# Kernel optimization log

Measured on AMD Instinct MI355X. Metric: run time of the kernel, lower is better.

Reference implementation:

```python
"""Hymba-style parallel hybrid decoder layer: RG-LRU head group + RetNet retention head group.

Inputs:  x (BATCH, SEQ, D_MODEL) float32 plus per-layer parameters (stacked over DEPTH).
Output:  (BATCH, SEQ, D_MODEL) = final RMSNorm of the residual stream after DEPTH layers.

Per layer:
  u = RMSNorm(h)
  [lru_x | lru_gate | q | k | v | ret_gate] = u @ W_in          (one combined projection)
  group A (RG-LRU):   causal depthwise conv(4) -> RG-LRU scan -> * gelu(lru_gate)
  group B (retention): rotary q,k -> chunkwise multi-scale retention -> per-head GroupNorm -> * swish(ret_gate)
  h = h + concat(A, B) @ W_out                                   (one output projection)
  h = h + SwiGLU(RMSNorm(h))
"""
import jax, jax.numpy as jnp
from jax import lax

D_MODEL = 2048
BATCH = 1
SEQ = 8192
DEPTH = 1

D_MIX = D_MODEL
D_LRU = D_MIX // 2
D_RET = D_MIX - D_LRU
LRU_BLOCKS = 8
LRU_BLOCK_W = D_LRU // LRU_BLOCKS
CONV_W = 4
LRU_C = 8.0
RET_HEADS = 8
RET_HD = D_RET // RET_HEADS
CHUNK = 128
ROPE_BASE = 10000.0
D_FF = ((8 * D_MODEL + 3 * 256 - 1) // (3 * 256)) * 256
EPS = 1e-6
SPLITS = (D_LRU, 2 * D_LRU, 2 * D_LRU + D_RET, 2 * D_LRU + 2 * D_RET, 2 * D_LRU + 3 * D_RET)
D_IN = 2 * D_LRU + 4 * D_RET


def rmsnorm(x, w):
    xf = x.astype(jnp.float32)
    y = xf * lax.rsqrt(jnp.mean(xf * xf, axis=-1, keepdims=True) + EPS)
    return (y * w.astype(jnp.float32)).astype(x.dtype)


def causal_depthwise_conv(x, w, b):
    S = x.shape[1]
    xp = jnp.pad(x, ((0, 0), (CONV_W - 1, 0), (0, 0)))
    y = b
    for tap in range(CONV_W):
        y = y + xp[:, tap:tap + S, :] * w[tap]
    return y


def rg_lru(u, wa, ba, wx, bx, lam):
    B, S, _ = u.shape
    uf = u.astype(jnp.float32)
    ub = uf.reshape(B, S, LRU_BLOCKS, LRU_BLOCK_W)
    r = jax.nn.sigmoid(jnp.einsum('bsnc,ncd->bsnd', ub, wa.astype(jnp.float32)).reshape(B, S, D_LRU) + ba)
    i = jax.nn.sigmoid(jnp.einsum('bsnc,ncd->bsnd', ub, wx.astype(jnp.float32)).reshape(B, S, D_LRU) + bx)
    log_a = LRU_C * r * jax.nn.log_sigmoid(lam.astype(jnp.float32))
    a = jnp.exp(log_a)
    b = jnp.sqrt(-jnp.expm1(2.0 * log_a)) * (i * uf)

    def combine(left, right):
        a1, b1 = left
        a2, b2 = right
        return a1 * a2, a2 * b1 + b2

    _, h = lax.associative_scan(combine, (a, b), axis=1)
    return h.astype(u.dtype)


def rope(t, cos, sin):
    half = t.shape[-1] // 2
    t1, t2 = t[..., :half], t[..., half:]
    c = cos[None, :, None, :]
    s = sin[None, :, None, :]
    return jnp.concatenate([t1 * c - t2 * s, t1 * s + t2 * c], axis=-1)


def retention(q, k, v, g, gn_w):
    B, S, _ = q.shape
    H, Dh, C = RET_HEADS, RET_HD, CHUNK
    N = S // C
    f32 = jnp.float32
    pos = jnp.arange(S, dtype=f32)
    inv_freq = ROPE_BASE ** (-jnp.arange(0, Dh, 2, dtype=f32) / Dh)
    ang = pos[:, None] * inv_freq[None, :]
    cos, sin = jnp.cos(ang), jnp.sin(ang)
    qh = rope(q.astype(f32).reshape(B, S, H, Dh), cos, sin)
    kh = rope(k.astype(f32).reshape(B, S, H, Dh), cos, sin) * (Dh ** -0.5)
    vh = v.astype(f32).reshape(B, S, H, Dh)
    qc = qh.reshape(B, N, C, H, Dh)
    kc = kh.reshape(B, N, C, H, Dh)
    vc = vh.reshape(B, N, C, H, Dh)

    log_gamma = jnp.log1p(-jnp.exp2(-5.0 - jnp.arange(H, dtype=f32)))
    idx = jnp.arange(C)
    diff = idx[:, None] - idx[None, :]
    causal = diff >= 0
    decay = jnp.where(causal[None], jnp.exp(log_gamma[:, None, None] * jnp.where(causal, diff, 0)[None].astype(f32)), 0.0)

    scores = jnp.einsum('bnqhd,bnkhd->bnhqk', qc, kc) * decay[None, None]
    inner = jnp.einsum('bnhqk,bnkhe->bnqhe', scores, vc)

    zeta = jnp.exp(log_gamma[None, :] * (C - 1 - idx).astype(f32)[:, None])
    kv = jnp.einsum('bnkhd,bnkhe->bnhde', kc * zeta[:, :, None], vc)
    chunk_decay = jnp.exp(log_gamma * C)[:, None, None]

    def step(R, kv_n):
        return R * chunk_decay + kv_n, R

    _, R_prev = lax.scan(step, jnp.zeros((B, H, Dh, Dh), f32), jnp.moveaxis(kv, 1, 0))
    R_prev = jnp.moveaxis(R_prev, 0, 1)

    xi = jnp.exp(log_gamma[None, :] * (idx + 1).astype(f32)[:, None])
    cross = jnp.einsum('bnqhd,bnhde->bnqhe', qc * xi[:, :, None], R_prev)
    o = (inner + cross).reshape(B, S, H, Dh)

    mu = jnp.mean(o, axis=-1, keepdims=True)
    var = jnp.mean(jnp.square(o - mu), axis=-1, keepdims=True)
    on = ((o - mu) * lax.rsqrt(var + EPS)).reshape(B, S, D_RET) * gn_w.astype(f32)
    return (jax.nn.silu(g.astype(f32)) * on).astype(q.dtype)


def setup_inputs(seed: int = 0) -> dict:
    key = jax.random.key(seed)
    ks = jax.random.split(key, 20)
    f32 = jnp.float32

    def nrm(k, shape, scale):
        return jax.random.normal(k, shape, f32) * scale

    u = jax.random.uniform(ks[8], (DEPTH, D_LRU), f32, 0.9, 0.999)
    s = u ** (1.0 / LRU_C)
    lru_lambda = jnp.log(s) - jnp.log1p(-s)
    return {
        "x": nrm(ks[0], (BATCH, SEQ, D_MODEL), 1.0),
        "ln1_w": 1.0 + nrm(ks[1], (DEPTH, D_MODEL), 0.02),
        "w_in": nrm(ks[2], (DEPTH, D_MODEL, D_IN), D_MODEL ** -0.5),
        "conv_w": nrm(ks[3], (DEPTH, CONV_W, D_LRU), CONV_W ** -0.5),
        "conv_b": nrm(ks[4], (DEPTH, D_LRU), 0.01),
        "gate_a_w": nrm(ks[5], (DEPTH, LRU_BLOCKS, LRU_BLOCK_W, LRU_BLOCK_W), LRU_BLOCK_W ** -0.5),
        "gate_a_b": nrm(ks[6], (DEPTH, D_LRU), 0.01),
        "gate_x_w": nrm(ks[7], (DEPTH, LRU_BLOCKS, LRU_BLOCK_W, LRU_BLOCK_W), LRU_BLOCK_W ** -0.5),
        "gate_x_b": nrm(ks[9], (DEPTH, D_LRU), 0.01),
        "lru_lambda": lru_lambda,
        "ret_gn_w": 1.0 + nrm(ks[10], (DEPTH, D_RET), 0.02),
        "w_out": nrm(ks[11], (DEPTH, D_MIX, D_MODEL), D_MIX ** -0.5),
        "ln2_w": 1.0 + nrm(ks[12], (DEPTH, D_MODEL), 0.02),
        "w_ffn_gate": nrm(ks[13], (DEPTH, D_MODEL, D_FF), D_MODEL ** -0.5),
        "w_ffn_up": nrm(ks[14], (DEPTH, D_MODEL, D_FF), D_MODEL ** -0.5),
        "w_ffn_down": nrm(ks[15], (DEPTH, D_FF, D_MODEL), D_FF ** -0.5),
        "final_norm_w": 1.0 + nrm(ks[16], (D_MODEL,), 0.02),
    }


def reference(x, ln1_w, w_in, conv_w, conv_b, gate_a_w, gate_a_b, gate_x_w, gate_x_b,
              lru_lambda, ret_gn_w, w_out, ln2_w, w_ffn_gate, w_ffn_up, w_ffn_down, final_norm_w):
    h = x
    for l in range(DEPTH):
        u = rmsnorm(h, ln1_w[l])
        proj = jnp.einsum('bsd,de->bse', u, w_in[l])
        lru_x, lru_g, q, k, v, ret_g = jnp.split(proj, SPLITS, axis=-1)
        lru_x = causal_depthwise_conv(lru_x, conv_w[l], conv_b[l])
        y_lru = rg_lru(lru_x, gate_a_w[l], gate_a_b[l], gate_x_w[l], gate_x_b[l], lru_lambda[l])
        y_lru = y_lru * jax.nn.gelu(lru_g)
        y_ret = retention(q, k, v, ret_g, ret_gn_w[l])
        y = jnp.concatenate([y_lru, y_ret], axis=-1)
        h = h + jnp.einsum('bse,ed->bsd', y, w_out[l])
        u = rmsnorm(h, ln2_w[l])
        ff = jax.nn.silu(jnp.einsum('bsd,df->bsf', u, w_ffn_gate[l])) * jnp.einsum('bsd,df->bsf', u, w_ffn_up[l])
        h = h + jnp.einsum('bsf,fd->bsd', ff, w_ffn_down[l])
    return rmsnorm(h, final_norm_w)
```

## Files before the change

kernel.hip:

```cpp
#include <hip/hip_runtime.h>
#include <hip/hip_cooperative_groups.h>
#include <cstdio>
#include <cstdint>
namespace cg = cooperative_groups;

#ifndef REP_MASK
#define REP_MASK 0
#endif
#ifndef MK_ONE_LAUNCH
#define MK_ONE_LAUNCH 1
#endif

#define LAS __attribute__((address_space(3)))
typedef unsigned short bf16_t;
typedef short bf16x8 __attribute__((ext_vector_type(8)));
typedef float f32x4 __attribute__((ext_vector_type(4)));
typedef float f32x2 __attribute__((ext_vector_type(2)));
typedef unsigned u32x4 __attribute__((ext_vector_type(4)));
typedef unsigned u32x2 __attribute__((ext_vector_type(2)));

constexpr int S_ = 8192, D_ = 2048, DIN = 6144, DLRU = 1024, DRET = 1024, DFF = 5632, NGU = 2 * DFF;
constexpr int NWAVES = 8, NTHR = 512;
constexpr float EPS = 1e-6f;
constexpr int LCH = 64;
// ... 306 lines not shown
__device__ __forceinline__ void xcd_barrier_complete(unsigned* bar, unsigned x, unsigned& nloc, unsigned& nx) {
    const unsigned G = gridDim.x * gridDim.y * gridDim.z;
    unsigned sum, cnt, mine, sp = 0u;
    for (;;) {
        sum = 0u; cnt = 0u; mine = 0u;
#pragma unroll
        for (unsigned j = 0; j < 16; ++j) { const unsigned c = xb_ld(&bar[XB_XCNT(j)]); sum += c; cnt += (c > 0u) ? 1u : 0u; mine = (j == x) ? c : mine; }
        if (sum == G) break;
        __builtin_amdgcn_s_sleep(1);
        if ((++sp & 255u) == 0u) { if (xb_ld(&bar[XB_TMO])) break; if (sp > XB_SPIN_CAP) { atomicAdd(&bar[XB_TMO], 1u); break; } }
    }
    nloc = mine > 0u ? mine : 1u; nx = cnt > 0u ? cnt : 1u;
}
__device__ __forceinline__ void xcd_barrier(const XcdBarrier& b) {
    asm volatile("s_waitcnt vmcnt(0)" ::: "memory");
    __syncthreads();
    if (threadIdx.x == 0) {
        unsigned* bar = b.bar;
        __builtin_amdgcn_s_waitcnt(0);
        unsigned nloc = b.st[0], nx = b.st[1];
        if (nloc == 0u) { xcd_barrier_complete(bar, b.x, nloc, nx); b.st[0] = nloc; b.st[1] = nx; }
        const unsigned old = xb_add(&bar[XB_XSUB(b.x)], 1u);
        const unsigned gen = old / nloc;
        if (old + 1u == (gen + 1u) * nloc) {
            __builtin_amdgcn_fence(__ATOMIC_RELEASE, "agent");
            asm volatile("s_waitcnt vmcnt(0)" ::: "memory");
            const unsigned og = xb_add(&bar[XB_TOP], 1u);
            const unsigned tg = og / nx;
            if (og + 1u == (tg + 1u) * nx) xb_add(&bar[XB_TOPGEN], 1u);
            else XB_SPIN(xb_ld(&bar[XB_TOPGEN]) == tg, bar);
            __builtin_amdgcn_fence(__ATOMIC_ACQUIRE, "agent");
            xb_add(&bar[XB_XGEN(b.x)], 1u);
            asm volatile("s_waitcnt vmcnt(0)" ::: "memory");
        } else {
            XB_SPIN(xb_ld(&bar[XB_XGEN(b.x)]) == gen, bar);
            __builtin_amdgcn_fence(__ATOMIC_ACQUIRE, "agent");
            asm volatile("s_waitcnt vmcnt(0)" ::: "memory");
        }
    }
    __syncthreads();
}

struct Args { const float* in[17]; float* out; unsigned char* ws; int ph_lo, ph_hi; };
struct Ctx {
    LAS unsigned char* lds; int tid, lane, wave, G, bid;
    const float *x, *ln1, *w_in, *conv_w, *conv_b, *ga_w, *ga_b, *gx_w, *gx_b, *lam, *gn_w, *w_out, *ln2, *w_g, *w_u, *w_d, *fnw;
    float* out; unsigned char* ws;
};

struct TDesc { const float* W; bf16_t* WT; const float* ks; int K, N, mode, item; };
__device__ __forceinline__ void t_load(const TDesc& d, int lane, float (&v)[32], f32x4& s0, f32x4& s1) {
    const int nblk = d.N >> 5, kb = d.item / nblk, nb = d.item - kb * nblk, k0 = 64 * kb, n0 = 32 * nb;
    const float* p = d.W + (size_t)(k0 + (lane >> 5)) * d.N + n0 + (lane & 31);
    const size_t rs2 = (size_t)2 * d.N;
#pragma unroll
    for (int i = 0; i < 32; ++i) v[i] = p[i * rs2];
    s0 = (f32x4){1.f, 1.f, 1.f, 1.f}; s1 = s0;
    if (d.ks) { const float* kp = d.ks + k0 + 8 * (lane & 7); s0 = *(const f32x4*)kp; s1 = *(const f32x4*)(kp + 4); }
}
__device__ __forceinline__ void t_store(const TDesc& d, int lane, const float (&v)[32], const f32x4 s0, const f32x4 s1, LAS float* scr) {
    const int nblk = d.N >> 5, kb = d.item / nblk, nb = d.item - kb * nblk, k0 = 64 * kb, n0 = 32 * nb;
#pragma unroll
    for (int i = 0; i < 32; ++i) { const int kk = 2 * i + (lane >> 5); scr[kk * 33 + (lane & 31)] = v[i]; }
    asm volatile("s_waitcnt lgkmcnt(0)" ::: "memory");
    const int c = lane & 7;
#pragma unroll
    for (int j = 0; j < 4; ++j) { const int n = (lane >> 3) + 8 * j; const LAS float* s = scr + (8 * c) * 33 + n;
        u32x4 o; o.x = pk2(s[0 * 33] * s0[0], s[1 * 33] * s0[1]); o.y = pk2(s[2 * 33] * s0[2], s[3 * 33] * s0[3]); o.z = pk2(s[4 * 33] * s1[0], s[5 * 33] * s1[1]); o.w = pk2(s[6 * 33] * s1[2], s[7 * 33] * s1[3]);
        const int ng = n0 + n;
        int drow = ng;
        if (d.mode == 1) drow = (ng >> 7) * 256 + (ng & 127);
        else if (d.mode == 2) drow = (ng >> 7) * 256 + 128 + (ng & 127);
        *(u32x4*)(d.WT + (size_t)drow * d.K + k0 + 8 * c) = o; }
    asm volatile("s_waitcnt lgkmcnt(0)" ::: "memory");
}
__device__ __forceinline__ bool p0_desc(const Ctx& F, int part, int it, TDesc& d) {
    constexpr int I_IN = (D_ / 64) * (DIN / 32), I_OUT = (D_ / 64) * (D_ / 32), I_G = (D_ / 64) * (DFF / 32), I_D = (DFF / 64) * (D_ / 32), I_LG = 8 * 2 * 4;
    d.ks = nullptr; d.mode = 0;
    if (part == 0) {
        if (it >= I_IN + 2 * I_LG) return false;
        int r = it;
        if (r < I_IN) { d.W = F.w_in; d.WT = (bf16_t*)(F.ws + WS_WIN); d.ks = F.ln1; d.K = D_; d.N = DIN; d.item = r; return true; } r -= I_IN;
        const bool isx = r >= I_LG; if (isx) r -= I_LG;
        const int blk = r >> 3;
        d.W = (isx ? F.gx_w : F.ga_w) + (size_t)blk * 16384; d.WT = (bf16_t*)(F.ws + (isx ? WS_GXT : WS_GAT)) + (size_t)blk * 16384; d.K = 128; d.N = 128; d.item = r & 7; return true;
    } else if (part == 1) {
        if (it >= I_OUT + 2 * I_G) return false;
        int r = it;
        if (r < I_OUT) { d.W = F.w_out; d.WT = (bf16_t*)(F.ws + WS_WOUT); d.K = D_; d.N = D_; d.item = r; return true; } r -= I_OUT;
        const bool isu = r >= I_G; if (isu) r -= I_G;
        d.W = isu ? F.w_u : F.w_g; d.WT = (bf16_t*)(F.ws + WS_WGU); d.ks = F.ln2; d.K = D_; d.N = DFF; d.mode = isu ? 2 : 1; d.item = r; return true;
    }
    if (it >= I_D) return false;
    d.W = F.w_d; d.WT = (bf16_t*)(F.ws + WS_WD); d.K = DFF; d.N = D_; d.item = it; return true;
}
__device__ __forceinline__ void x_load(const Ctx& F, int m, f32x4 (&v)[8]) {
    const f32x4* xr = (const f32x4*)(F.x + (size_t)m * D_) + F.lane;
#pragma unroll
    for (int j = 0; j < 8; ++j) v[j] = xr[64 * j];
}
__device__ __forceinline__ void x_store(const Ctx& F, int m, const f32x4 (&v)[8]) {
    float s = 0.f;
#pragma unroll
    for (int j = 0; j < 8; ++j) s += (v[j][0] * v[j][0] + v[j][1] * v[j][1]) + (v[j][2] * v[j][2] + v[j][3] * v[j][3]);
    s = wave_sum(s);
    if (F.lane == 0) ((float*)(F.ws + WS_RSTD1))[m] = 1.0f / sqrtf(s * (1.0f / D_) + EPS);
    u32x2* o8 = (u32x2*)((bf16_t*)F.out + (size_t)m * D_) + F.lane;
#pragma unroll
    for (int j = 0; j < 8; ++j) { u32x2 w; w.x = pk2(v[j][0], v[j][1]); w.y = pk2(v[j][2], v[j][3]); o8[64 * j] = w; }
}
__device__ __forceinline__ void p0_prologue(Ctx& F, int part, int gw, int NGW) {
    LAS float* scr = (LAS float*)(F.lds + F.wave * 8704);
    {
        TDesc dA, dB; float vA[32], vB[32]; f32x4 a0, a1, b0, b1;
        int it = gw;
        bool hA = p0_desc(F, part, it, dA);
        if (hA) t_load(dA, F.lane, vA, a0, a1);
        while (hA) {
            const bool hB = p0_desc(F, part, it + NGW, dB);
            if (hB) t_load(dB, F.lane, vB, b0, b1);
            t_store(dA, F.lane, vA, a0, a1, scr);
            if (!hB) break;
            hA = p0_desc(F, part, it + 2 * NGW, dA);
            if (hA) t_load(dA, F.lane, vA, a0, a1);
            t_store(dB, F.lane, vB, b0, b1, scr);
            it += 2 * NGW;
        }
    }
    if (part != 0) return;
    {
        f32x4 vA[8], vB[8];
        int m = gw;
        if (m < S_) x_load(F, m, vA);
        while (m < S_) {
            const int mb = m + NGW;
            if (mb < S_) x_load(F, mb, vB);
            x_store(F, m, vA);
            if (mb >= S_) break;
            m = mb + NGW;
            if (m < S_) x_load(F, m, vA);
            x_store(F, mb, vB);
        }
    }
}

template <bool FINAL>
__device__ __forceinline__ void p2_lru(Ctx& F, int cpart, int cbase, int cstep, int cslots) {
    const bf16_t* proj = (const bf16_t*)(F.ws + WS_PROJ);
    const bf16_t* GaT = (const bf16_t*)(F.ws + WS_GAT); const bf16_t* GxT = (const bf16_t*)(F.ws + WS_GXT);
    float* Atot = (float*)(F.ws + WS_ATOT); float* Hend = (float*)(F.ws + WS_HEND);
    const float* carry = (const float*)(F.ws + WS_CARRY); bf16_t* Y = (bf16_t*)(F.ws + WS_Y);
    LAS float* XC = (LAS float*)F.lds;
    LAS float* HB = (LAS float*)(F.lds + 33792);
    const int w = F.wave, lane = F.lane, r16 = lane & 15, g4 = lane >> 4;
    int curn = -1; bf16x8 Ba[4], Bx[4]; float bar = 0.f, bxr = 0.f, kch = 0.f;
    float cw0[4] = {0.f, 0.f, 0.f, 0.f}, cw1[4] = {0.f, 0.f, 0.f, 0.f}; f32x2 cb = (f32x2){0.f, 0.f};
    unsigned xn[11];
    { const int it0 = F.bid; const int n0 = it0 & 7, tb = (it0 >> 3) * LCH + w * 8 - 3;
#pragma unroll
      for (int i = 0; i < 11; ++i) { const int t = tb + i; xn[i] = 0u; if (it0 < NLCH * 8 && t >= 0) xn[i] = *(const unsigned*)(proj + (size_t)t * DIN + n0 * 128 + 2 * lane); } }
    LAS float* cscr = (LAS float*)(F.lds + 69632 + w * 8704);
    int slot = 0;
    for (int it = F.bid; it < NLCH * 8; it += F.G, ++slot) {
        const int n = it & 7, chunk = it >> 3, t0 = chunk * LCH;
        const int chl = 16 * w + r16, ch = n * 128 + chl;
        TDesc cd; float cv[32]; f32x4 cs0, cs1;
        const bool hc = (slot < cslots) && p0_desc(F, cpart, cbase + slot * cstep, cd);
        if (n != curn) { curn = n;
#pragma unroll
            for (int kk = 0; kk < 4; ++kk) { Ba[kk] = *(const bf16x8*)(GaT + ((size_t)n * 128 + chl) * 128 + 32 * kk + 8 * g4); Bx[kk] = *(const bf16x8*)(GxT + ((size_t)n * 128 + chl) * 128 + 32 * kk + 8 * g4); }
            bar = F.ga_b[ch]; bxr = F.gx_b[ch];
            const float lm = F.lam[ch]; const float logsig = -log1pf(expf(-lm));
            kch = 8.0f * logsig;
#pragma unroll
            for (int k = 0; k < 4; ++k) { const f32x2 c2 = *(const f32x2*)(F.conv_w + k * DLRU + n * 128 + 2 * lane); cw0[k] = c2[0]; cw1[k] = c2[1]; }
            cb = *(const f32x2*)(F.conv_b + n * 128 + 2 * lane);
        }
        const int etok = F.tid >> 3, ec16 = (F.tid & 7) * 16;
        u32x4 gq0 = (u32x4){0u, 0u, 0u, 0u}, gq1 = gq0; float Hc = 0.f;
        if constexpr (FINAL) { const bf16_t* gp = proj + (size_t)(t0 + etok) * DIN + DLRU + n * 128 + ec16; gq0 = *(const u32x4*)gp; gq1 = *(const u32x4*)(gp + 8); Hc = carry[chunk * DLRU + ch]; }
        { const int cp = lane, tg = w;
          float xw0[11], xw1[11];
#pragma unroll
          for (int i = 0; i < 11; ++i) { xw0[i] = bf_lo(xn[i]); xw1[i] = bf_hi(xn[i]); }
#pragma unroll
          for (int j = 0; j < 8; ++j) { float y0 = cb[0], y1 = cb[1];
#pragma unroll
              for (int k = 0; k < 4; ++k) { y0 += cw0[k] * xw0[j + k]; y1 += cw1[k] * xw1[j + k]; }
              *(LAS f32x2*)(XC + (tg * 8 + j) * 132 + 2 * cp) = (f32x2){y0, y1}; }
        }
        __syncthreads();
        { const int itn = it + F.G; const int nn = itn & 7, tb = (itn >> 3) * LCH + w * 8 - 3;
          if (itn < NLCH * 8) {
#pragma unroll
            for (int i = 0; i < 11; ++i) xn[i] = *(const unsigned*)(proj + (size_t)(tb + i) * DIN + nn * 128 + 2 * lane); } }
        if (hc) t_load(cd, lane, cv, cs0, cs1);
        float Pc = 1.f;
#pragma unroll
        for (int m = 0; m < 4; ++m) {
            f32x4 ar = (f32x4){0.f, 0.f, 0.f, 0.f}, ax = (f32x4){0.f, 0.f, 0.f, 0.f};
#pragma unroll
            for (int kk = 0; kk < 4; ++kk) { const LAS float* xr = XC + (16 * m + r16) * 132 + 32 * kk + 8 * g4;
                const f32x4 x0 = *(const LAS f32x4*)xr, x1 = *(const LAS f32x4*)(xr + 4);
                u32x4 pw; pw.x = pk2(x0[0], x0[1]); pw.y = pk2(x0[2], x0[3]); pw.z = pk2(x1[0], x1[1]); pw.w = pk2(x1[2], x1[3]);
                const bf16x8 af = __builtin_bit_cast(bf16x8, pw);
                ar = __builtin_amdgcn_mfma_f32_16x16x32_bf16(af, Ba[kk], ar, 0, 0, 0);
                ax = __builtin_amdgcn_mfma_f32_16x16x32_bf16(af, Bx[kk], ax, 0, 0, 0); }
            float P[4], H[4];
#pragma unroll
            for (int jj = 0; jj < 4; ++jj) { const int tok = 16 * m + 4 * g4 + jj;
                const float xc = XC[tok * 132 + chl];
                const float r = sigm(ar[jj] + bar), ig = sigm(ax[jj] + bxr);
                const float la = kch * r;
                const float a = __builtin_amdgcn_exp2f(la * 1.4426950408889634f);
                const float z = 2.0f * la;
                const float om = z > -4e-3f ? -z * (1.f + z * (0.5f + z * (1.f / 6.f))) : __builtin_fmaf(-a, a, 1.0f);
                const float b = __builtin_amdgcn_sqrtf(fmaxf(om, 0.f)) * (ig * xc);
                if (jj == 0) { P[0] = a; H[0] = b; } else { P[jj] = a * P[jj - 1]; H[jj] = a * H[jj - 1] + b; } }
            float Pt = P[3], Ht = H[3];
            float Pq = __shfl_up(Pt, 16), Hq = __shfl_up(Ht, 16); if (g4 >= 1) { Ht = Pt * Hq + Ht; Pt = Pt * Pq; }
            Pq = __shfl_up(Pt, 32); Hq = __shfl_up(Ht, 32); if (g4 >= 2) { Ht = Pt * Hq + Ht; Pt = Pt * Pq; }
            float Pe = __shfl_up(Pt, 16), He = __shfl_up(Ht, 16); if (g4 == 0) { Pe = 1.f; He = 0.f; }
            if constexpr (FINAL) {
                const float Hpre = Pe * Hc + He;
#pragma unroll
                for (int jj = 0; jj < 4; ++jj) HB[(16 * m + 4 * g4 + jj) * 132 + chl] = P[jj] * Hpre + H[jj];
            }
            const float Ptile = __shfl(Pt, r16 + 48), Htile = __shfl(Ht, r16 + 48);
            Hc = Ptile * Hc + Htile; Pc = Ptile * Pc;
        }
        if constexpr (!FINAL) { if (g4 == 0) { Atot[chunk * DLRU + ch] = Pc; Hend[chunk * DLRU + ch] = Hc; } }
        __syncthreads();
        if constexpr (FINAL) {
            const LAS float* hr = HB + etok * 132 + ec16;
            float hv[16], g[16];
#pragma unroll
            for (int q = 0; q < 4; ++q) { const f32x4 v = *(const LAS f32x4*)(hr + 4 * q); hv[4 * q] = v[0]; hv[4 * q + 1] = v[1]; hv[4 * q + 2] = v[2]; hv[4 * q + 3] = v[3]; }
#pragma unroll
            for (int q = 0; q < 4; ++q) { g[2 * q] = bf_lo(gq0[q]); g[2 * q + 1] = bf_hi(gq0[q]); g[8 + 2 * q] = bf_lo(gq1[q]); g[8 + 2 * q + 1] = bf_hi(gq1[q]); }
            float o[16];
#pragma unroll
            for (int j = 0; j < 16; ++j) { const float u = 0.7978845608028654f * (g[j] + 0.044715f * g[j] * g[j] * g[j]); o[j] = hv[j] * g[j] * sigm(2.0f * u); }
            u32x4 w0, w1;
#pragma unroll
            for (int q = 0; q < 4; ++q) { w0[q] = pk2(o[2 * q], o[2 * q + 1]); w1[q] = pk2(o[8 + 2 * q], o[8 + 2 * q + 1]); }
            bf16_t* yo = Y + (size_t)(t0 + etok) * D_ + n * 128 + ec16;
            *(u32x4*)yo = w0; *(u32x4*)(yo + 8) = w1;
        }
        if (hc) t_store(cd, lane, cv, cs0, cs1, cscr);
    }
}

__device__ __forceinline__ void rope8(const u32x4 a, const u32x4 b, const f32x4 c0, const f32x4 c1, const f32x4 s0, const f32x4 s1, float scale, u32x4& oa, u32x4& ob) {
    float x1[8], x2[8], c[8], s[8], o1[8], o2[8];
#pragma unroll
    for (int i = 0; i < 4; ++i) { x1[2 * i] = bf_lo(a[i]); x1[2 * i + 1] = bf_hi(a[i]); x2[2 * i] = bf_lo(b[i]); x2[2 * i + 1] = bf_hi(b[i]); c[i] = c0[i]; c[4 + i] = c1[i]; s[i] = s0[i]; s[4 + i] = s1[i]; }
#pragma unroll
    for (int i = 0; i < 8; ++i) { o1[i] = (x1[i] * c[i] - x2[i] * s[i]) * scale; o2[i] = (x1[i] * s[i] + x2[i] * c[i]) * scale; }
#pragma unroll
    for (int i = 0; i < 4; ++i) { oa[i] = pk2(o1[2 * i], o1[2 * i + 1]); ob[i] = pk2(o2[2 * i], o2[2 * i + 1]); }
}
struct RopeC { float hi[16], lo[16]; };
__device__ __forceinline__ void rope_init(RopeC& R, int g4) {
#pragma unroll
    for (int j = 0; j < 16; ++j) { const int f = 32 * (j >> 3) + 8 * g4 + (j & 7);
        const double c = exp2(-(double)f * (13.287712379549449 / 64.0)) * 0.15915494309189535;
        const float hh = (float)c; R.hi[j] = hh; R.lo[j] = (float)(c - (double)hh); }
}
template <int K2>
__device__ __forceinline__ void rope_cs(const RopeC& R, float tpos, f32x4& c0, f32x4& c1, f32x4& s0, f32x4& s1) {
#pragma unroll
    for (int i = 0; i < 8; ++i) { const float hh = R.hi[K2 * 8 + i], p = tpos * hh, e = __builtin_fmaf(tpos, hh, -p);
        const float r = __builtin_amdgcn_fractf(p) + (e + tpos * R.lo[K2 * 8 + i]);
        const float cv = __builtin_amdgcn_cosf(r), sv = __builtin_amdgcn_sinf(r);
        if (i < 4) { c0[i] = cv; s0[i] = sv; } else { c1[i - 4] = cv; s1[i - 4] = sv; } }
}
__device__ __forceinline__ float log2gamma(int h) { return log1pf(-exp2f(-5.0f - (float)h)) * 1.4426950408889634f; }

__device__ __forceinline__ void p2_ret(Ctx& F) {
    const bf16_t* proj = (const bf16_t*)(F.ws + WS_PROJ);
    bf16_t* kvT = (bf16_t*)(F.ws + WS_KV);
    LAS bf16_t* KT = (LAS bf16_t*)F.lds;
    LAS bf16_t* VT = (LAS bf16_t*)(F.lds + 34816);
    const int w = F.wave, lane = F.lane, r16 = lane & 15, g4 = lane >> 4;
    const int tl = 16 * w + r16;
    RopeC RC; rope_init(RC, g4);
    u32x4 kc[4], vc[4];
#pragma unroll
    for (int kk = 0; kk < 4; ++kk) { kc[kk] = (u32x4){0u, 0u, 0u, 0u}; vc[kk] = kc[kk]; }
    if (F.bid < NRCH * 8) { const bf16_t* prow = proj + (size_t)((F.bid >> 3) * RCH + tl) * DIN + (F.bid & 7) * 128 + 8 * g4;
#pragma unroll
        for (int kk = 0; kk < 4; ++kk) { kc[kk] = *(const u32x4*)(prow + 3072 + 32 * kk); vc[kk] = *(const u32x4*)(prow + 4096 + 32 * kk); } }
    for (int it = F.bid; it < NRCH * 8; it += F.G) {
        const int h = it & 7, n = it >> 3, t0 = n * RCH;
        const float lg2 = log2gamma(h);
        u32x4 kr[4];
        { f32x4 c0, c1, s0, s1; const float tpos = (float)(t0 + tl);
          rope_cs<0>(RC, tpos, c0, c1, s0, s1); rope8(kc[0], kc[2], c0, c1, s0, s1, 0.08838834764831845f, kr[0], kr[2]);
          rope_cs<1>(RC, tpos, c0, c1, s0, s1); rope8(kc[1], kc[3], c0, c1, s0, s1, 0.08838834764831845f, kr[1], kr[3]); }
        const float zeta = __builtin_amdgcn_exp2f((float)(127 - tl) * lg2);
#pragma unroll
        for (int kk = 0; kk < 4; ++kk)
#pragma unroll
            for (int i = 0; i < 4; ++i) { const int d = 32 * kk + 8 * g4 + 2 * i;
                KT[d * 136 + tl] = (bf16_t)(kr[kk][i] & 0xffffu); KT[(d + 1) * 136 + tl] = (bf16_t)(kr[kk][i] >> 16);
                const unsigned vz = pk2(bf_lo(vc[kk][i]) * zeta, bf_hi(vc[kk][i]) * zeta);
                VT[d * 136 + tl] = (bf16_t)(vz & 0xffffu); VT[(d + 1) * 136 + tl] = (bf16_t)(vz >> 16); }
        __syncthreads();
        { const int itn = it + F.G;
          if (itn < NRCH * 8) { const bf16_t* prow = proj + (size_t)((itn >> 3) * RCH + tl) * DIN + (itn & 7) * 128 + 8 * g4;
#pragma unroll
            for (int kk = 0; kk < 4; ++kk) { kc[kk] = *(const u32x4*)(prow + 3072 + 32 * kk); vc[kk] = *(const u32x4*)(prow + 4096 + 32 * kk); } } }
        bf16x8 af[4];
#pragma unroll
        for (int kk = 0; kk < 4; ++kk) af[kk] = *(const LAS bf16x8*)(KT + (16 * w + r16) * 136 + 32 * kk + 8 * g4);
        bf16_t* dst = kvT + ((size_t)(n * 8 + h) * 128 + r16) * 128 + 16 * w + 4 * g4;
#pragma unroll
        for (int ne = 0; ne < 8; ++ne) { f32x4 acc = (f32x4){0.f, 0.f, 0.f, 0.f};
#pragma unroll
            for (int kk = 0; kk < 4; ++kk) { const bf16x8 bfr = *(const LAS bf16x8*)(VT + (16 * ne + r16) * 136 + 32 * kk + 8 * g4); acc = __builtin_amdgcn_mfma_f32_16x16x32_bf16(af[kk], bfr, acc, 0, 0, 0); }
            u32x2 o; o.x = pk2_sw(acc[0], acc[1]); o.y = pk2_sw(acc[2], acc[3]);
            *(u32x2*)(dst + (size_t)(16 * ne) * 128) = o; }
        __syncthreads();
    }
}

__device__ __forceinline__ void p3_carries(Ctx& F) {
    const int gw = F.wave * F.G + F.bid, NGW = F.G * NWAVES, lane = F.lane;
    const bf16_t* kvT = (const bf16_t*)(F.ws + WS_KV); bf16_t* Rp = (bf16_t*)(F.ws + WS_RP);
    const float* Atot = (const float*)(F.ws + WS_ATOT); const float* Hend = (const float*)(F.ws + WS_HEND); float* carry = (float*)(F.ws + WS_CARRY);
    constexpr int NRT = 8 * 128 * 128 / 128;
    constexpr int NLT = DLRU / 8;
    for (int task = gw; task < NRT + NLT; task += NGW) {
        if (task < NRT) {
            const int e2 = task * 128 + 2 * lane, h = e2 >> 14;
            const float gC = exp2f(128.0f * log2gamma(h));
            unsigned kv[NRCH];
#pragma unroll
            for (int j = 0; j < NRCH; ++j) kv[j] = *(const unsigned*)(kvT + (size_t)j * 131072 + e2);
            float r0 = 0.f, r1 = 0.f;
#pragma unroll
            for (int j = 0; j < NRCH; ++j) { *(unsigned*)(Rp + (size_t)j * 131072 + e2) = pk2(r0, r1); r0 = r0 * gC + bf_lo(kv[j]); r1 = r1 * gC + bf_hi(kv[j]); }
        } else {
            const int ch = (task - NRT) * 8 + (lane & 7), seg = lane >> 3, c0 = seg * 16;
            float av[16], hv[16];
#pragma unroll
            for (int j = 0; j < 16; ++j) { av[j] = Atot[(c0 + j) * DLRU + ch]; hv[j] = Hend[(c0 + j) * DLRU + ch]; }
            float A = 1.f, H = 0.f;
#pragma unroll
            for (int j = 0; j < 16; ++j) { H = av[j] * H + hv[j]; A = av[j] * A; }
#pragma unroll
            for (int o = 8; o < 64; o <<= 1) { const float Ap = __shfl_up(A, o), Hp = __shfl_up(H, o); if (lane >= o) { H = A * Hp + H; A = A * Ap; } }
            float Hc = __shfl_up(H, 8); if (seg == 0) Hc = 0.f;
#pragma unroll
            for (int j = 0; j < 16; ++j) { carry[(c0 + j) * DLRU + ch] = Hc; Hc = av[j] * Hc + hv[j]; }
        }
    }
}

__device__ __forceinline__ void p4_ret_preload(Ctx& F, u32x4 (&qc)[4], u32x4 (&kc)[4], u32x4 (&vc)[4], u32x4 (&gq)[4]) {
    const bf16_t* proj = (const bf16_t*)(F.ws + WS_PROJ);
    const int w = F.wave, lane = F.lane, r16 = lane & 15, g4 = lane >> 4, orow = lane >> 2, ocol = (lane & 3) * 32, tl = 16 * w + r16;
#pragma unroll
    for (int kk = 0; kk < 4; ++kk) { qc[kk] = (u32x4){0u, 0u, 0u, 0u}; kc[kk] = qc[kk]; vc[kk] = qc[kk]; gq[kk] = qc[kk]; }
    if (F.bid < NRCH * 8) { const int h0 = F.bid & 7, tb = (F.bid >> 3) * RCH;
        const bf16_t* prow = proj + (size_t)(tb + tl) * DIN + h0 * 128 + 8 * g4;
#pragma unroll
        for (int kk = 0; kk < 4; ++kk) { qc[kk] = *(const u32x4*)(prow + 2048 + 32 * kk); kc[kk] = *(const u32x4*)(prow + 3072 + 32 * kk); vc[kk] = *(const u32x4*)(prow + 4096 + 32 * kk); }
        const bf16_t* gp = proj + (size_t)(tb + 16 * w + orow) * DIN + 5120 + h0 * 128 + ocol;
#pragma unroll
        for (int i = 0; i < 4; ++i) gq[i] = *(const u32x4*)(gp + 8 * i); }
}
__device__ __forceinline__ void p4_ret(Ctx& F, u32x4 (&qc)[4], u32x4 (&kc)[4], u32x4 (&vc)[4], u32x4 (&gq)[4]) {
    const bf16_t* proj = (const bf16_t*)(F.ws + WS_PROJ); bf16_t* Y = (bf16_t*)(F.ws + WS_Y);
    const bf16_t* Rp = (const bf16_t*)(F.ws + WS_RP);
    LAS bf16_t* KS = (LAS bf16_t*)F.lds;
    LAS bf16_t* VT = (LAS bf16_t*)(F.lds + 34816);
    LAS unsigned char* RL = F.lds + 104448;
    const int w = F.wave, lane = F.lane, r16 = lane & 15, g4 = lane >> 4;
    LAS bf16_t* PS = (LAS bf16_t*)(F.lds + 69632) + w * (16 * 136);
    const int orow = lane >> 2, ocol = (lane & 3) * 32;
    const int tl = 16 * w + r16;
    RopeC RC; rope_init(RC, g4);
    for (int it = F.bid; it < NRCH * 8; it += F.G) {
        const int h = it & 7, n = it >> 3, t0 = n * RCH;
        const float lg2 = log2gamma(h);
        { const char* rg = (const char*)(Rp + (size_t)(n * 8 + h) * 16384);
#pragma unroll
          for (int i = 0; i < 4; ++i) { const int e = i * 32 + w * 4 + (lane >> 4), pos = lane & 15;
              __builtin_amdgcn_global_load_lds((const unsigned*)(rg + e * 256 + ((pos ^ (e & 15)) * 16)), (LAS unsigned*)(RL + i * 8192 + w * 1024), 16, 0, 0); } }
        u32x4 qf[4], go[4];
        {
            u32x4 kr[4];
            { f32x4 c0, c1, s0, s1; const float tpos = (float)(t0 + tl);
              rope_cs<0>(RC, tpos, c0, c1, s0, s1); rope8(qc[0], qc[2], c0, c1, s0, s1, 1.0f, qf[0], qf[2]); rope8(kc[0], kc[2], c0, c1, s0, s1, 0.08838834764831845f, kr[0], kr[2]);
              rope_cs<1>(RC, tpos, c0, c1, s0, s1); rope8(qc[1], qc[3], c0, c1, s0, s1, 1.0f, qf[1], qf[3]); rope8(kc[1], kc[3], c0, c1, s0, s1, 0.08838834764831845f, kr[1], kr[3]); }
#pragma unroll
            for (int kk = 0; kk < 4; ++kk) { *(LAS u32x4*)(KS + tl * 136 + 32 * kk + 8 * g4) = kr[kk];
#pragma unroll
                for (int i = 0; i < 4; ++i) { const int e = 32 * kk + 8 * g4 + 2 * i; VT[e * 136 + tl] = (bf16_t)(vc[kk][i] & 0xffffu); VT[(e + 1) * 136 + tl] = (bf16_t)(vc[kk][i] >> 16); } }
#pragma unroll
            for (int i = 0; i < 4; ++i) go[i] = gq[i];
        }
        asm volatile("s_waitcnt vmcnt(0)" ::: "memory");
        __syncthreads();
        { const int itn = it + F.G;
          if (itn < NRCH * 8) { const int hn = itn & 7, tb = (itn >> 3) * RCH;
            const bf16_t* prow = proj + (size_t)(tb + tl) * DIN + hn * 128 + 8 * g4;
#pragma unroll
            for (int kk = 0; kk < 4; ++kk) { qc[kk] = *(const u32x4*)(prow + 2048 + 32 * kk); kc[kk] = *(const u32x4*)(prow + 3072 + 32 * kk); vc[kk] = *(const u32x4*)(prow + 4096 + 32 * kk); }
            const bf16_t* gp = proj + (size_t)(tb + 16 * w + orow) * DIN + 5120 + hn * 128 + ocol;
#pragma unroll
            for (int i = 0; i < 4; ++i) gq[i] = *(const u32x4*)(gp + 8 * i); } }
#pragma unroll
        for (int nn = 0; nn < 8; ++nn) {
            if (nn <= w) {
                f32x4 acc = (f32x4){0.f, 0.f, 0.f, 0.f};
#pragma unroll
                for (int kk = 0; kk < 4; ++kk) { const bf16x8 kf = *(const LAS bf16x8*)(KS + (16 * nn + r16) * 136 + 32 * kk + 8 * g4); acc = __builtin_amdgcn_mfma_f32_16x16x32_bf16(__builtin_bit_cast(bf16x8, qf[kk]), kf, acc, 0, 0, 0); }
#pragma unroll
                for (int jj = 0; jj < 4; ++jj) { const int diff = (16 * w + 4 * g4 + jj) - (16 * nn + r16);
                    const float p = diff >= 0 ? acc[jj] * __builtin_amdgcn_exp2f((float)diff * lg2) : 0.f;
                    PS[(4 * g4 + jj) * 136 + 16 * nn + r16] = (bf16_t)(pk2(p, 0.f) & 0xffffu); }
            } else if (nn <= (w | 1)) {
#pragma unroll
                for (int jj = 0; jj < 4; ++jj) PS[(4 * g4 + jj) * 136 + 16 * nn + r16] = (bf16_t)0;
            }
        }
        asm volatile("s_waitcnt lgkmcnt(0)" ::: "memory");
        f32x4 O[8];
#pragma unroll
        for (int ne = 0; ne < 8; ++ne) O[ne] = (f32x4){0.f, 0.f, 0.f, 0.f};
#pragma unroll
        for (int k2 = 0; k2 < 4; ++k2) {
            if (k2 <= (w >> 1)) {
                const bf16x8 pf = *(const LAS bf16x8*)(PS + r16 * 136 + 32 * k2 + 8 * g4);
#pragma unroll
                for (int ne = 0; ne < 8; ++ne) { const bf16x8 vf = *(const LAS bf16x8*)(VT + (16 * ne + r16) * 136 + 32 * k2 + 8 * g4); O[ne] = __builtin_amdgcn_mfma_f32_16x16x32_bf16(pf, vf, O[ne], 0, 0, 0); }
            }
        }
        float xi[4];
#pragma unroll
        for (int jj = 0; jj < 4; ++jj) xi[jj] = __builtin_amdgcn_exp2f((float)(16 * w + 4 * g4 + jj + 1) * lg2);
#pragma unroll
        for (int ne = 0; ne < 8; ++ne) { f32x4 cx = (f32x4){0.f, 0.f, 0.f, 0.f};
#pragma unroll
            for (int kk = 0; kk < 4; ++kk) { const bf16x8 rf = *(const LAS bf16x8*)(RL + (16 * ne + r16) * 256 + (((4 * kk + g4) ^ r16) * 16)); cx = __builtin_amdgcn_mfma_f32_16x16x32_bf16(__builtin_bit_cast(bf16x8, qf[kk]), rf, cx, 0, 0, 0); }
#pragma unroll
            for (int jj = 0; jj < 4; ++jj) O[ne][jj] += xi[jj] * cx[jj]; }
        float gnw[8];
#pragma unroll
        for (int ne = 0; ne < 8; ++ne) gnw[ne] = F.gn_w[h * 128 + 16 * ne + r16];
#pragma unroll
        for (int jj = 0; jj < 4; ++jj) {
            float s = 0.f;
#pragma unroll
            for (int ne = 0; ne < 8; ++ne) s += O[ne][jj];
            s += __shfl_xor(s, 1); s += __shfl_xor(s, 2); s += __shfl_xor(s, 4); s += __shfl_xor(s, 8);
            const float mu = s * (1.0f / 128.0f); float q = 0.f;
#pragma unroll
            for (int ne = 0; ne < 8; ++ne) { const float d = O[ne][jj] - mu; q += d * d; }
            q += __shfl_xor(q, 1); q += __shfl_xor(q, 2); q += __shfl_xor(q, 4); q += __shfl_xor(q, 8);
            const float rstd = __builtin_amdgcn_rsqf(q * (1.0f / 128.0f) + EPS);
#pragma unroll
            for (int ne = 0; ne < 8; ++ne) { const float on = (O[ne][jj] - mu) * rstd * gnw[ne];
                PS[(4 * g4 + jj) * 136 + 16 * ne + r16] = (bf16_t)(pk2(on, 0.f) & 0xffffu); }
        }
        asm volatile("s_waitcnt lgkmcnt(0)" ::: "memory");
        { bf16_t* yo = Y + (size_t)(t0 + 16 * w + orow) * D_ + DLRU + h * 128 + ocol;
#pragma unroll
          for (int i = 0; i < 4; ++i) { const u32x4 ov = *(const LAS u32x4*)(PS + orow * 136 + ocol + 8 * i); u32x4 wv;
#pragma unroll
              for (int j = 0; j < 4; ++j) { const float g0 = bf_lo(go[i][j]), g1 = bf_hi(go[i][j]); wv[j] = pk2(bf_lo(ov[j]) * (g0 * sigm(g0)), bf_hi(ov[j]) * (g1 * sigm(g1))); }
              *(u32x4*)(yo + 8 * i) = wv; } }
        __syncthreads();
    }
}

__device__ __forceinline__ void p8_final(Ctx& F) {
    const int gw = F.bid * NWAVES + F.wave, NGW = F.G * NWAVES;
    const float* ss3 = (const float*)(F.ws + WS_SS3);
    for (int m = gw; m < S_; m += NGW) {
        const f32x4 p0 = *(const f32x4*)(ss3 + (size_t)m * 8), p1 = *(const f32x4*)(ss3 + (size_t)m * 8 + 4);
        const float tot = ((p0[0] + p0[1]) + (p0[2] + p0[3])) + ((p1[0] + p1[1]) + (p1[2] + p1[3]));
        const float rstd = 1.0f / sqrtf(tot * (1.0f / D_) + EPS);
        f32x4* xr = (f32x4*)(F.out + (size_t)m * D_) + F.lane; const f32x4* wr = (const f32x4*)F.fnw + F.lane;
#pragma unroll
        for (int j = 0; j < 8; ++j) { const f32x4 v = xr[64 * j], wv = wr[64 * j]; xr[64 * j] = v * rstd * wv; }
    }
}

__global__ void __launch_bounds__(NTHR, 2) hymba_fwd(Args args) {
    extern __shared__ __attribute__((aligned(16))) unsigned char lds_raw[];
    Ctx F;
    F.lds = (LAS unsigned char*)lds_raw;
    F.tid = threadIdx.x; F.lane = F.tid & 63; F.wave = __builtin_amdgcn_readfirstlane(F.tid >> 6); F.G = gridDim.x; F.bid = blockIdx.x;
    F.x = args.in[0]; F.ln1 = args.in[1]; F.w_in = args.in[2]; F.conv_w = args.in[3]; F.conv_b = args.in[4]; F.ga_w = args.in[5]; F.ga_b = args.in[6]; F.gx_w = args.in[7];
    F.gx_b = args.in[8]; F.lam = args.in[9]; F.gn_w = args.in[10]; F.w_out = args.in[11]; F.ln2 = args.in[12]; F.w_g = args.in[13]; F.w_u = args.in[14]; F.w_d = args.in[15]; F.fnw = args.in[16];
    F.out = args.out; F.ws = args.ws;
    const int lo = args.ph_lo, hi = args.ph_hi;
#define IN(k) (lo <= (k) && (k) < hi)
#define SEAM(k) do { if (IN(k) && IN((k) + 1)) { xcd_barrier(bar); } } while (0)
    unsigned char* ws = args.ws;
    XcdBarrier bar; bar.bar = (unsigned*)(ws + WS_BAR); bar.x = 0; bar.st = (volatile LAS unsigned*)(F.lds + LDS_CTL);
    if (hi - lo > 1) {
        if (F.tid < 4) ((LAS unsigned*)(F.lds + LDS_CTL))[F.tid] = 0u;
        __syncthreads();
        bar = xcd_barrier_post((unsigned*)(ws + WS_BAR), (volatile LAS unsigned*)(F.lds + LDS_CTL));
    }
    if (lo == 12345) cg::this_grid().sync();

    if (IN(0)) { p0_prologue(F, 0, F.bid * NWAVES + F.wave, F.G * NWAVES); }
    SEAM(0);
    if (IN(1)) {
        pg8::Gemm g{(const bf16_t*)F.out, (const bf16_t*)(ws + WS_WIN), S_, DIN, D_}; pg8::StaticOrder S; S.init(S_, DIN, F.G, F.bid);
        pg8::EpiProj E{(bf16_t*)(ws + WS_PROJ), DIN, (const float*)(ws + WS_RSTD1)};
        pg8::gemm_phase<pg8::EpiProj, pg8::StaticOrder, true, true>(F.lds, g, S, E);
        if (REP_MASK & 2) pg8::gemm_phase<pg8::EpiProj, pg8::StaticOrder, true, true>(F.lds, g, S, E);
    }
    SEAM(1);
    if (IN(2)) { p2_lru<false>(F, 1, F.bid * NWAVES + F.wave, F.G * NWAVES, 4);   p2_ret(F); }
    SEAM(2);
    u32x4 pq[4], pk[4], pv[4], pg[4];
    if (IN(3)) { p4_ret_preload(F, pq, pk, pv, pg); p3_carries(F); }
    SEAM(3);
    if (IN(4)) { if (!IN(3)) p4_ret_preload(F, pq, pk, pv, pg); p4_ret(F, pq, pk, pv, pg);   p2_lru<true>(F, 1, (F.bid + 4 * F.G) * NWAVES + F.wave, F.G * NWAVES, 1 << 20);
        p0_prologue(F, 1, (F.bid + (4 + (NLCH * 8 + F.G - 1) / F.G) * F.G) * NWAVES + F.wave, F.G * NWAVES); }
    SEAM(4);
    if (IN(5)) {
        pg8::Gemm g{(const bf16_t*)(ws + WS_Y), (const bf16_t*)(ws + WS_WOUT), S_, D_, D_}; pg8::StaticOrder S; S.init(S_, D_, F.G, F.bid);
        pg8::EpiResid E{(const bf16_t*)F.out, nullptr, (bf16_t*)(ws + WS_H1B), D_, (float*)(ws + WS_SS2)};
        pg8::gemm_phase<pg8::EpiResid, pg8::StaticOrder, false, true>(F.lds, g, S, E);
        if (REP_MASK & 32) pg8::gemm_phase<pg8::EpiResid, pg8::StaticOrder, false, true>(F.lds, g, S, E);
    }
    SEAM(5);
    if (IN(6)) {
        pg8::Gemm g{(const bf16_t*)(ws + WS_H1B), (const bf16_t*)(ws + WS_WGU), S_, NGU, D_}; pg8::StaticOrder S; S.init(S_, NGU, F.G, F.bid);
        pg8::EpiSwiglu E{(bf16_t*)(ws + WS_FF), DFF, (const float*)(ws + WS_SS2)};
        pg8::gemm_phase<pg8::EpiSwiglu, pg8::StaticOrder, true, true>(F.lds, g, S, E);
        if (REP_MASK & 64) pg8::gemm_phase<pg8::EpiSwiglu, pg8::StaticOrder, true, true>(F.lds, g, S, E);
        const int nun = (S_ / 256) * (NGU / 256), full = nun / F.G, rem = nun % F.G;
        if (rem == 0) p0_prologue(F, 2, F.bid * NWAVES + F.wave, F.G * NWAVES);
        else if (F.bid >= rem) p0_prologue(F, 2, (F.bid - rem) * NWAVES + F.wave, (F.G - rem) * NWAVES);
        (void)full;
    }
    SEAM(6);
    if (IN(7)) {
        pg8::Gemm g{(const bf16_t*)(ws + WS_FF), (const bf16_t*)(ws + WS_WD), S_, D_, DFF}; pg8::StaticOrder S; S.init(S_, D_, F.G, F.bid);
        if (REP_MASK & 128) { pg8::EpiNull E{(float*)(ws + WS_SS2)}; pg8::gemm_phase<pg8::EpiNull, pg8::StaticOrder, false, true>(F.lds, g, S, E); }
        if (hi - lo > 1) {
            pg8::EpiFinal E{(const bf16_t*)(ws + WS_H1B), F.out, D_, (float*)(ws + WS_SS3), (unsigned*)(ws + WS_PCNT), F.fnw, (unsigned*)(ws + WS_PCNT + 32 * 256)};
            pg8::gemm_phase<pg8::EpiFinal, pg8::StaticOrder, false, true>(F.lds, g, S, E);
        } else {
            pg8::EpiResid E{(const bf16_t*)(ws + WS_H1B), F.out, nullptr, D_, (float*)(ws + WS_SS3)};
            pg8::gemm_phase<pg8::EpiResid, pg8::StaticOrder, false, true>(F.lds, g, S, E);
        }
    }
    if (hi - lo <= 1) { if (IN(8)) { p8_final(F); } }
#undef IN
#undef SEAM
}

extern "C" void kernel_launch(void* const* d_in, const int* in_sizes, int n_in, void* d_out, int out_size, void* d_ws, size_t ws_size, hipStream_t stream) {
    static int grid = 0;
    if (grid == 0) {
        if (n_in != 17 || out_size != S_ * D_ || ws_size < WS_END) { fprintf(stderr, "kernel_launch: unexpected shapes: n_in %d out %d ws %zu (need %zu)\n", n_in, out_size, ws_size, (size_t)WS_END); grid = -1; return; }
        int dev = 0, cus = 0, per_cu = 0;
        (void)hipGetDevice(&dev); (void)hipDeviceGetAttribute(&cus, hipDeviceAttributeMultiprocessorCount, dev);
        if (hipFuncSetAttribute((const void*)hymba_fwd, hipFuncAttributeMaxDynamicSharedMemorySize, LDS_BYTES) != hipSuccess) { fprintf(stderr, "kernel_launch: hipFuncSetAttribute failed\n"); grid = -1; return; }
        (void)hipOccupancyMaxActiveBlocksPerMultiprocessor(&per_cu, (const void*)hymba_fwd, NTHR, LDS_BYTES);
        (void)hipGetLastError();
        if (per_cu < 1) { fprintf(stderr, "kernel_launch: occupancy query says %d blocks per CU\n", per_cu); per_cu = 1; }
        grid = cus;
        if (grid != 256) fprintf(stderr, "kernel_launch: grid %d != 256: the residual GEMM phases need one unit per workgroup\n", grid);
    }
    if (grid < 0) return;
    Args a{};
    for (int i = 0; i < 17; ++i) a.in[i] = (const float*)d_in[i];
    a.out = (float*)d_out; a.ws = (unsigned char*)d_ws;
#if MK_ONE_LAUNCH
    if (hipMemsetAsync((char*)d_ws + WS_BAR, 0, CTL_ZERO_BYTES, stream) != hipSuccess) { fprintf(stderr, "kernel_launch: memset of barrier words failed\n"); return; }
    a.ph_lo = 0; a.ph_hi = 9;
    void* kargs[] = {&a};
    hipError_t e = hipLaunchCooperativeKernel((const void*)hymba_fwd, dim3(grid), dim3(NTHR), kargs, LDS_BYTES, stream);
    if (e != hipSuccess) fprintf(stderr, "kernel_launch: cooperative launch failed: %s (grid %d)\n", hipGetErrorString(e), grid);
#else
    for (int p = 0; p < 9; ++p) { a.ph_lo = p; a.ph_hi = p + 1; hipLaunchKernelGGL(hymba_fwd, dim3(grid), dim3(NTHR), LDS_BYTES, stream, a); }
#endif
}
```

Measured before the change: 859.8 us.

## Replace second RG-LRU scan pass with stored local states and carry fix-up

```diff
diff --git a/kernel.hip b/kernel.hip
--- a/kernel.hip
+++ b/kernel.hip
@@ -482,6 +482,8 @@
     const float* carry = (const float*)(F.ws + WS_CARRY); bf16_t* Y = (bf16_t*)(F.ws + WS_Y);
     LAS float* XC = (LAS float*)F.lds;
     LAS float* HB = (LAS float*)(F.lds + 33792);
+    LAS bf16_t* HL = (LAS bf16_t*)(F.lds + 33792); LAS bf16_t* PL = (LAS bf16_t*)(F.lds + 51200);
+    bf16_t* hlocB = (bf16_t*)F.out + (size_t)S_ * D_; bf16_t* pcumB = hlocB + (size_t)S_ * DLRU;
     const int w = F.wave, lane = F.lane, r16 = lane & 15, g4 = lane >> 4;
     int curn = -1; bf16x8 Ba[4], Bx[4]; float bar = 0.f, bxr = 0.f, kch = 0.f;
     float cw0[4] = {0.f, 0.f, 0.f, 0.f}, cw1[4] = {0.f, 0.f, 0.f, 0.f}; f32x2 cb = (f32x2){0.f, 0.f};
@@ -555,12 +557,23 @@
                 const float Hpre = Pe * Hc + He;
 #pragma unroll
                 for (int jj = 0; jj < 4; ++jj) HB[(16 * m + 4 * g4 + jj) * 132 + chl] = P[jj] * Hpre + H[jj];
+            } else {
+                const float Hpre = Pe * Hc + He, Ppre = Pe * Pc;
+#pragma unroll
+                for (int jj = 0; jj < 4; ++jj) { const unsigned hp = pk2(P[jj] * Hpre + H[jj], P[jj] * Ppre);
+                    HL[(16 * m + 4 * g4 + jj) * 136 + chl] = (bf16_t)(hp & 0xffffu); PL[(16 * m + 4 * g4 + jj) * 136 + chl] = (bf16_t)(hp >> 16); }
             }
             const float Ptile = __shfl(Pt, r16 + 48), Htile = __shfl(Ht, r16 + 48);
             Hc = Ptile * Hc + Htile; Pc = Ptile * Pc;
         }
         if constexpr (!FINAL) { if (g4 == 0) { Atot[chunk * DLRU + ch] = Pc; Hend[chunk * DLRU + ch] = Hc; } }
         __syncthreads();
+        if constexpr (!FINAL) {
+            const size_t go = (size_t)(t0 + etok) * DLRU + n * 128 + ec16;
+            const u32x4 h0 = *(const LAS u32x4*)(HL + etok * 136 + ec16), h1 = *(const LAS u32x4*)(HL + etok * 136 + ec16 + 8);
+            const u32x4 p0 = *(const LAS u32x4*)(PL + etok * 136 + ec16), p1 = *(const LAS u32x4*)(PL + etok * 136 + ec16 + 8);
+            *(u32x4*)(hlocB + go) = h0; *(u32x4*)(hlocB + go + 8) = h1; *(u32x4*)(pcumB + go) = p0; *(u32x4*)(pcumB + go + 8) = p1;
+        }
         if constexpr (FINAL) {
             const LAS float* hr = HB + etok * 132 + ec16;
             float hv[16], g[16];
@@ -807,6 +820,24 @@
     }
 }
 
+__device__ __forceinline__ void p4_lru_fix(Ctx& F) {
+    const bf16_t* proj = (const bf16_t*)(F.ws + WS_PROJ); bf16_t* Y = (bf16_t*)(F.ws + WS_Y);
+    const bf16_t* hlocB = (const bf16_t*)F.out + (size_t)S_ * D_; const bf16_t* pcumB = hlocB + (size_t)S_ * DLRU;
+    const float* carry = (const float*)(F.ws + WS_CARRY);
+    for (int i = F.bid * NTHR + F.tid; i < S_ * (DLRU / 8); i += F.G * NTHR) {
+        const int t = i >> 7, c = (i & 127) * 8;
+        const u32x4 hl = *(const u32x4*)(hlocB + (size_t)t * DLRU + c), pc = *(const u32x4*)(pcumB + (size_t)t * DLRU + c), gw = *(const u32x4*)(proj + (size_t)t * DIN + DLRU + c);
+        const float* cp = carry + (size_t)(t >> 6) * DLRU + c; const f32x4 c0 = *(const f32x4*)cp, c1 = *(const f32x4*)(cp + 4);
+        u32x4 o;
+#pragma unroll
+        for (int q = 0; q < 4; ++q) { const float ca = q < 2 ? c0[2 * q] : c1[2 * q - 4], cb = q < 2 ? c0[2 * q + 1] : c1[2 * q - 3];
+            const float ha = bf_lo(hl[q]) + bf_lo(pc[q]) * ca, hb = bf_hi(hl[q]) + bf_hi(pc[q]) * cb, ga = bf_lo(gw[q]), gb = bf_hi(gw[q]);
+            const float ua = 0.7978845608028654f * (ga + 0.044715f * ga * ga * ga), ub = 0.7978845608028654f * (gb + 0.044715f * gb * gb * gb);
+            o[q] = pk2(ha * ga * sigm(2.0f * ua), hb * gb * sigm(2.0f * ub)); }
+        *(u32x4*)(Y + (size_t)t * D_ + c) = o;
+    }
+}
+
 __device__ __forceinline__ void p8_final(Ctx& F) {
     const int gw = F.bid * NWAVES + F.wave, NGW = F.G * NWAVES;
     const float* ss3 = (const float*)(F.ws + WS_SS3);
@@ -854,8 +885,9 @@
     u32x4 pq[4], pk[4], pv[4], pg[4];
     if (IN(3)) { p4_ret_preload(F, pq, pk, pv, pg); p3_carries(F); }
     SEAM(3);
-    if (IN(4)) { if (!IN(3)) p4_ret_preload(F, pq, pk, pv, pg); p4_ret(F, pq, pk, pv, pg);   p2_lru<true>(F, 1, (F.bid + 4 * F.G) * NWAVES + F.wave, F.G * NWAVES, 1 << 20);
-        p0_prologue(F, 1, (F.bid + (4 + (NLCH * 8 + F.G - 1) / F.G) * F.G) * NWAVES + F.wave, F.G * NWAVES); }
+    if (IN(4)) { if (!IN(3)) p4_ret_preload(F, pq, pk, pv, pg); p4_ret(F, pq, pk, pv, pg);
+        p4_lru_fix(F);
+        p0_prologue(F, 1, (F.bid + 4 * F.G) * NWAVES + F.wave, F.G * NWAVES); }
     SEAM(4);
     if (IN(5)) {
         pg8::Gemm g{(const bf16_t*)(ws + WS_Y), (const bf16_t*)(ws + WS_WOUT), S_, D_, D_}; pg8::StaticOrder S; S.init(S_, D_, F.G, F.bid);
```

After: 857.7 us. No clear change (-0.2%).
